# Optimization experiments

Measured on AMD Instinct MI355X. Metric: run time of the kernel, lower is better.

Reference implementation:

```python
"""Hybrid streaming-encoder trunk: 4 interleaved residual layers.

Layer i uses token mixer (i mod 2):
  0 -> chunked spatial-gating MLP (gMLP SGU, 128-position causal blocks, 16 channel groups)
  1 -> RWKV-7 time mixing (token shift, data-dependent decay, generalized delta-rule state)
Every layer is followed by a gated ConvFFN channel mixer (causal depthwise conv, width 3).
Pre-RMSNorm before every sub-layer, plain residual adds, one final RMSNorm.

Input  x: (BATCH, SEQ, D_MODEL) float32
Output  : (BATCH, SEQ, D_MODEL)
"""
import jax, jax.numpy as jnp
from jax import lax

D_MODEL = 1024
BATCH = 8
SEQ = 4096
DEPTH = 4

CHUNK = 64
N_MIXERS = 2
N_A_LAYERS = (DEPTH + 1) // 2
N_B_LAYERS = DEPTH // 2

SGU_CHUNK = 2 * CHUNK
SGU_HALF = D_MODEL
SGU_GROUPS = 16
SGU_GROUP_DIM = SGU_HALF // SGU_GROUPS

RWKV_HEAD_DIM = 64
RWKV_HEADS = D_MODEL // RWKV_HEAD_DIM
DECAY_LORA = 64
AAA_LORA = 64
GATE_LORA = 160
GN_EPS = 64e-5
N_SHIFT_MIX = 6

FFN_DIM = 2816
CONV_WIDTH = 3
RMS_EPS = 1e-6


def rms_norm(x, g):
    xf = x.astype(jnp.float32)
    y = xf * lax.rsqrt(jnp.mean(xf * xf, axis=-1, keepdims=True) + RMS_EPS)
    return (y * g.astype(jnp.float32)).astype(x.dtype)


def sgu_mixer(h, w_in, b_in, g_v, w_s, b_s, w_out):
    """gMLP spatial gating: out = (u * (W_s v + b)) W_out, W_s lower-triangular per 128-block."""
    B, S, _ = h.shape
    z = jax.nn.gelu(h @ w_in + b_in, approximate=False)
    u, v = jnp.split(z, 2, axis=-1)
    v = rms_norm(v, g_v)
    n_blk = S // SGU_CHUNK
    v = v.reshape(B, n_blk, SGU_CHUNK, SGU_GROUPS, SGU_GROUP_DIM)
    causal = jnp.tril(jnp.ones((SGU_CHUNK, SGU_CHUNK), dtype=bool))
    w_causal = jnp.where(causal[None], w_s, 0)
    v = jnp.einsum('gts,bnsgc->bntgc', w_causal, v) + b_s.T[None, None, :, :, None]
    y = u * v.reshape(B, S, SGU_HALF)
    return y @ w_out


def token_shift(x):
    return jnp.pad(x, ((0, 0), (1, 0), (0, 0)))[:, :-1]


def wkv7_scan(r, w, k, v, a, b):
    """S_t = S_{t-1} diag(w_t) + (S_{t-1} a_t) b_t^T + v_t k_t^T ; y_t = S_t r_t.
    All inputs (B,S,H,N) float32; state (B,H,N_v,N_k)."""
    B, S, H, N = r.shape

    def step(state, inp):
        r_t, w_t, k_t, v_t, a_t, b_t = inp
        sa = jnp.einsum('bhvk,bhk->bhv', state, a_t)
        state = (state * w_t[:, :, None, :]
                 + sa[..., None] * b_t[:, :, None, :]
                 + v_t[..., None] * k_t[:, :, None, :])
        y_t = jnp.einsum('bhvk,bhk->bhv', state, r_t)
        return state, y_t

    xs = tuple(jnp.swapaxes(t, 0, 1) for t in (r, w, k, v, a, b))
    s0 = jnp.zeros((B, H, N, N), jnp.float32)
    _, ys = lax.scan(step, s0, xs)
    return jnp.swapaxes(ys, 0, 1)


def rwkv7_mixer(h, mu, w_r, w_k, w_v, w_o, w0, w1, w2, a0, a1, a2,
                g1, g2, k_k, k_a, r_k, ln_w, ln_b):
    B, S, D = h.shape
    H, N = RWKV_HEADS, RWKV_HEAD_DIM
    f32 = jnp.float32
    xx = token_shift(h) - h
    xr = h + xx * mu[0]
    xw = h + xx * mu[1]
    xk = h + xx * mu[2]
    xv = h + xx * mu[3]
    xa = h + xx * mu[4]
    xg = h + xx * mu[5]
    r = xr @ w_r
    k = xk @ w_k
    v = xv @ w_v
    w = -jax.nn.softplus(-(w0 + jnp.tanh(xw @ w1) @ w2)) - 0.5
    a = jax.nn.sigmoid(a0 + (xa @ a1) @ a2)
    g = jax.nn.sigmoid(xg @ g1) @ g2

    def heads(t):
        return t.reshape(B, S, H, N).astype(f32)

    kk = heads(k * k_k)
    kk = kk * lax.rsqrt(jnp.maximum(jnp.sum(kk * kk, -1, keepdims=True), 1e-24))
    k = k * (1 + (a - 1) * k_a)
    r_h, k_h, v_h, a_h = heads(r), heads(k), heads(v), heads(a)
    decay = jnp.exp(-jnp.exp(heads(w)))
    y = wkv7_scan(r_h, decay, k_h, v_h, -kk, kk * a_h)
    mean = jnp.mean(y, -1, keepdims=True)
    var = jnp.mean(jnp.square(y - mean), -1, keepdims=True)
    y = ((y - mean) * lax.rsqrt(var + GN_EPS)).reshape(B, S, D)
    y = y * ln_w.astype(f32) + ln_b.astype(f32)
    bonus = jnp.sum(r_h * k_h * r_k.astype(f32), -1, keepdims=True) * v_h
    y = (y + bonus.reshape(B, S, D)).astype(h.dtype)
    return (y * g) @ w_o


def conv_ffn(h, w_up, conv_w, conv_b, w_down):
    """Gated MLP with causal depthwise conv (width 3) between up-projection and activation."""
    S = h.shape[1]
    z = h @ w_up
    zp = jnp.pad(z, ((0, 0), (CONV_WIDTH - 1, 0), (0, 0)))
    z = sum(zp[:, j:j + S] * conv_w[j] for j in range(CONV_WIDTH)) + conv_b
    gate, val = jnp.split(z, 2, axis=-1)
    return (jax.nn.silu(gate) * val) @ w_down


def setup_inputs(seed: int = 0) -> dict:
    key = jax.random.key(seed)
    ks = iter(jax.random.split(key, 40))
    f32 = jnp.float32

    def nrm(shape, scale):
        return jax.random.normal(next(ks), shape, f32) * scale

    def gain(shape):
        return 1.0 + 0.05 * jax.random.normal(next(ks), shape, f32)

    D, NA, NB = D_MODEL, N_A_LAYERS, N_B_LAYERS
    H2, F2 = 2 * SGU_HALF, 2 * FFN_DIM
    return {
        "x": nrm((BATCH, SEQ, D), 1.0),
        "norm_mix_g": gain((DEPTH, D)),
        "norm_ffn_g": gain((DEPTH, D)),
        "norm_final_g": gain((D,)),
        "sgu_w_in": nrm((NA, D, H2), D ** -0.5),
        "sgu_b_in": nrm((NA, H2), 0.02),
        "sgu_g_v": gain((NA, SGU_HALF)),
        "sgu_w_s": nrm((NA, SGU_GROUPS, SGU_CHUNK, SGU_CHUNK), 0.5 * SGU_CHUNK ** -0.5),
        "sgu_b_s": gain((NA, SGU_GROUPS, SGU_CHUNK)),
        "sgu_w_out": nrm((NA, SGU_HALF, D), SGU_HALF ** -0.5),
        "rwkv_mu": jax.random.uniform(next(ks), (NB, N_SHIFT_MIX, D), f32),
        "rwkv_w_r": nrm((NB, D, D), D ** -0.5),
        "rwkv_w_k": nrm((NB, D, D), D ** -0.5),
        "rwkv_w_v": nrm((NB, D, D), D ** -0.5),
        "rwkv_w_o": nrm((NB, D, D), D ** -0.5),
        "rwkv_w0": jax.random.uniform(next(ks), (NB, D), f32, minval=-6.0, maxval=-1.0),
        "rwkv_w1": nrm((NB, D, DECAY_LORA), 0.1 * D ** -0.5),
        "rwkv_w2": nrm((NB, DECAY_LORA, D), 0.1 * DECAY_LORA ** -0.5),
        "rwkv_a0": nrm((NB, D), 0.1),
        "rwkv_a1": nrm((NB, D, AAA_LORA), 0.1 * D ** -0.5),
        "rwkv_a2": nrm((NB, AAA_LORA, D), 0.1 * AAA_LORA ** -0.5),
        "rwkv_g1": nrm((NB, D, GATE_LORA), D ** -0.5),
        "rwkv_g2": nrm((NB, GATE_LORA, D), GATE_LORA ** -0.5),
        "rwkv_k_k": 0.85 + 0.05 * jax.random.normal(next(ks), (NB, D), f32),
        "rwkv_k_a": gain((NB, D)),
        "rwkv_r_k": nrm((NB, RWKV_HEADS, RWKV_HEAD_DIM), 0.1),
        "rwkv_ln_w": gain((NB, D)),
        "rwkv_ln_b": nrm((NB, D), 0.02),
        "ffn_w_up": nrm((DEPTH, D, F2), D ** -0.5),
        "ffn_conv_w": nrm((DEPTH, CONV_WIDTH, F2), CONV_WIDTH ** -0.5),
        "ffn_conv_b": nrm((DEPTH, F2), 0.02),
        "ffn_w_down": nrm((DEPTH, FFN_DIM, D), FFN_DIM ** -0.5),
    }


def reference(x, norm_mix_g, norm_ffn_g, norm_final_g,
              sgu_w_in, sgu_b_in, sgu_g_v, sgu_w_s, sgu_b_s, sgu_w_out,
              rwkv_mu, rwkv_w_r, rwkv_w_k, rwkv_w_v, rwkv_w_o,
              rwkv_w0, rwkv_w1, rwkv_w2, rwkv_a0, rwkv_a1, rwkv_a2,
              rwkv_g1, rwkv_g2, rwkv_k_k, rwkv_k_a, rwkv_r_k, rwkv_ln_w, rwkv_ln_b,
              ffn_w_up, ffn_conv_w, ffn_conv_b, ffn_w_down):
    h = x
    for i in range(DEPTH):
        hn = rms_norm(h, norm_mix_g[i])
        j = i // N_MIXERS
        if i % N_MIXERS == 0:
            h = h + sgu_mixer(hn, sgu_w_in[j], sgu_b_in[j], sgu_g_v[j],
                              sgu_w_s[j], sgu_b_s[j], sgu_w_out[j])
        else:
            h = h + rwkv7_mixer(hn, rwkv_mu[j], rwkv_w_r[j], rwkv_w_k[j], rwkv_w_v[j], rwkv_w_o[j],
                                rwkv_w0[j], rwkv_w1[j], rwkv_w2[j],
                                rwkv_a0[j], rwkv_a1[j], rwkv_a2[j],
                                rwkv_g1[j], rwkv_g2[j], rwkv_k_k[j], rwkv_k_a[j], rwkv_r_k[j],
                                rwkv_ln_w[j], rwkv_ln_b[j])
        h = h + conv_ffn(rms_norm(h, norm_ffn_g[i]), ffn_w_up[i], ffn_conv_w[i],
                         ffn_conv_b[i], ffn_w_down[i])
    return rms_norm(h, norm_final_g)
```

## Files before the change

### kernel.hip

```cpp
#include <hip/hip_runtime.h>
#include <hip/hip_cooperative_groups.h>
#include <cstdio>
#include <cstdint>
#include <cmath>
namespace cg = cooperative_groups;
#ifndef MK_PROBE
#define MK_PROBE 0
#endif
#ifndef MK_PROBE_SEL
#define MK_PROBE_SEL 0
#endif
namespace pg8 {
#define PG8_LAS __attribute__((address_space(3)))
typedef unsigned short bf16_t;
typedef short bf16x8 __attribute__((ext_vector_type(8)));
typedef float f32x4 __attribute__((ext_vector_type(4)));
typedef float f32x2 __attribute__((ext_vector_type(2)));
typedef unsigned u32x4 __attribute__((ext_vector_type(4)));
typedef unsigned u32x2 __attribute__((ext_vector_type(2)));
constexpr int BM = 256, BK = 64, HALF = 128, HTB = HALF * BK * 2  , STAGE_BYTES = 8 * HTB, NXCD = 8, WGM = 8;

__host__ __device__ __forceinline__ int lds_byte(int r, int c) { const int st = (r >> 4) * 2 + (c >> 5), rr = r & 15, cc = c & 31, ob = rr * 64 + cc * 2; return st * 1024 + (ob ^ (((ob >> 9) & 1) << 5)); }
__host__ __device__ __forceinline__ void stage_rc(int b, int& R, int& C) { const int st = b / 1024, sb = b % 1024, swz = sb ^ (((sb >> 9) & 1) << 5); R = (st >> 1) * 16 + swz / 64; C = (st & 1) * 32 + (swz % 64) / 2; }
__host__ __device__ __forceinline__ int perm32(int rho) { const int n = rho >> 4, i = rho & 15; return 8 * (i >> 2) + 4 * n + (i & 3); }

struct Unit { int pm, pn; };
struct Gemm { const bf16_t* A; const bf16_t* Bt; int M, N, K, lda; };

struct StaticOrder {
    int nM, nN, nwg, G, c;
    __host__ __device__ void init(int nM_, int N, int G_, int c_) { nM = nM_; nN = N / BM; nwg = nM * nN; G = G_; c = c_; }
    __host__ __device__ bool next(int i, Unit& u) const {
        const long L = (long)i * G + c; if (L >= nwg) return false;
        int wgid = (int)L; { const int q = nwg / NXCD, r = nwg % NXCD, xcd = wgid % NXCD, off = wgid / NXCD; wgid = (xcd < r ? xcd * (q + 1) : r * (q + 1) + (xcd - r) * q) + off; }
        const int nig = WGM * nN, gid = wgid / nig, fm = gid * WGM, gsz = (nM - fm) < WGM ? (nM - fm) : WGM;
        u.pm = fm + ((wgid % nig) % gsz); u.pn = (wgid % nig) / gsz; return true;
    }
};

__device__ __forceinline__ unsigned cvt_pk_bf16(float lo, float hi) { unsigned r; asm volatile("v_cvt_pk_bf16_f32 %0, %1, %2" : "=v"(r) : "v"(lo), "v"(hi)); return r; }
__device__ __forceinline__ f32x2 gelu_pk(f32x2 v) {
    const f32x2 av = __builtin_elementwise_abs(v), d = av * 0.2316418882f + 1.0f;
    f32x2 t; t.x = __builtin_amdgcn_rcpf(d.x); t.y = __builtin_amdgcn_rcpf(d.y);
// ... 79 lines not shown
        for (int a = 0; a < 2; ++a)
#pragma unroll
            for (int b = 0; b < 2; ++b)
#pragma unroll
                for (int m = 0; m < 4; ++m)
#pragma unroll
                    for (int n = 0; n < 2; ++n) acc[a][b][m][n] = (f32x4){0.f, 0.f, 0.f, 0.f};
        cur = nxt; cA = nA; cB = nB; ++ui;
        if constexpr (ALIGN_EPI) { if (wr == 1) PG8_BAR; }
    }
    PG8_WAIT_V(0);
    if constexpr (!ALIGN_EPI) { if (wr == 0) PG8_BAR; }
    PG8_BAR;
#undef PG8_ABASE
#undef PG8_KA
#undef PG8_SA
#undef PG8_SB
#undef PG8_STAGE
#undef PG8_LDA
#undef PG8_LDB
#undef PG8_MMA
#undef PG8_WAIT_V
#undef PG8_WAIT_L
#undef PG8_BAR
#undef PG8_SCHED
}
}
using pg8::bf16_t; using pg8::f32x4; using pg8::f32x2; using pg8::u32x4; using pg8::u32x2; using pg8::Unit; using pg8::cvt_pk_bf16;
#define LAS __attribute__((address_space(3)))
constexpr int BATCH = 8, SEQ = 4096, D = 1024, M = BATCH * SEQ, FF = 2816, FF2 = 5632;
constexpr int PADR = 8, SEQP = SEQ + PADR;
constexpr float RMS_EPS = 1e-6f, GN_EPS = 64e-5f;
constexpr size_t MiB = 1u << 20;
constexpr size_t WS_CTL = 0, CTL_BYTES = 16384;
constexpr size_t WS_WSTAT = 2 * MiB;
constexpr size_t WJ_IN = 0, WJ_OUT = 4 * MiB, WJ_RKV = 6 * MiB, WJ_L2WA = 20 * MiB, WJ_L2G = 20 * MiB + 512 * 1024, WJ_O = 21 * MiB, WJ_STRIDE = 23 * MiB;
constexpr size_t WS_WFFN = 48 * MiB;
constexpr size_t WS_WDOWN = WS_WFFN + 11 * MiB;
constexpr size_t WS_A = 67 * MiB;
constexpr size_t WS_P = 134 * MiB;
constexpr size_t P_R = WS_P, P_K = WS_P + 64 * MiB, P_V = WS_P + 128 * MiB, P_LW = WS_P + 192 * MiB, P_LA = WS_P + 256 * MiB, P_WA = WS_P + 320 * MiB, P_GL = WS_P + 328 * MiB;
constexpr size_t P_U = WS_P, P_SV = WS_P + 64 * MiB;
constexpr size_t P_Z = WS_P, P_ACT = WS_P + 176 * MiB;
constexpr size_t WS_PA = WS_P + 352 * MiB, WS_PB = WS_PA + 2 * MiB, WS_PV = WS_PB + 2 * MiB;
constexpr size_t WS_END = WS_PV + 2 * MiB;

struct Args {
    const float* in[32]; float* out; unsigned char* ws; int ph_lo, ph_hi;
};
enum { I_X = 0, I_NMIX, I_NFFN, I_NFIN, I_SWIN, I_SBIN, I_SGV, I_SWS, I_SBS, I_SWOUT, I_MU, I_WR, I_WK, I_WV, I_WO, I_W0, I_W1, I_W2, I_A0, I_A1, I_A2, I_G1, I_G2, I_KK, I_KA, I_RK, I_LNW, I_LNB, I_FUP, I_FCW, I_FCB, I_FDN };

__device__ __forceinline__ float bf2f(unsigned short b) { return __uint_as_float((unsigned)b << 16); }
__device__ __forceinline__ float bflo(unsigned w) { return __uint_as_float(w << 16); }
__device__ __forceinline__ float bfhi(unsigned w) { return __uint_as_float(w & 0xffff0000u); }
__device__ __forceinline__ float wave_sum(float v) {
#pragma unroll
    for (int o = 1; o < 64; o <<= 1) v += __shfl_xor(v, o);
    return v;
}
__device__ __forceinline__ float row_rstd(const float* P, int row) { const f32x4* p = (const f32x4*)(P + (size_t)row * 16); const f32x4 a = p[0], b = p[1], c = p[2], d = p[3];
    const float s = ((a.x + a.y) + (a.z + a.w)) + ((b.x + b.y) + (b.z + b.w)) + ((c.x + c.y) + (c.z + c.w)) + ((d.x + d.y) + (d.z + d.w)); return rsqrtf(s * (1.f / D) + RMS_EPS); }
__device__ __forceinline__ void row_rstd4(const float* P, int row0, int rstride, int lo, int hi, float (&rs)[4]) {
    f32x4 p[4][4];
#pragma unroll
    for (int m = 0; m < 4; ++m) { int r = row0 + m * rstride; r = r < lo ? lo : (r > hi ? hi : r); const f32x4* q = (const f32x4*)(P + (size_t)r * 16);
#pragma unroll
        for (int k = 0; k < 4; ++k) p[m][k] = q[k]; }
// ... 283 lines not shown
        for (int jj = 0; jj < 3; ++jj) { const int dt = 2 - jj; if (t - dt < 0) continue;
            const u32x4 zg = *(const u32x4*)(Z + (size_t)(ml - dt) * FF2 + f), zv = *(const u32x4*)(Z + (size_t)(ml - dt) * FF2 + FF + f);
            const float* wg = cw + (size_t)jj * FF2 + f; const float* wv = wg + FF;
            const unsigned zgw[4] = {zg.x, zg.y, zg.z, zg.w}, zvw[4] = {zv.x, zv.y, zv.z, zv.w};
#pragma unroll
            for (int e = 0; e < 4; ++e) { gsum[2 * e] += wg[2 * e] * bflo(zgw[e]); gsum[2 * e + 1] += wg[2 * e + 1] * bfhi(zgw[e]); vsum[2 * e] += wv[2 * e] * bflo(zvw[e]); vsum[2 * e + 1] += wv[2 * e + 1] * bfhi(zvw[e]); } }
        float o[8];
#pragma unroll
        for (int e = 0; e < 8; ++e) o[e] = gsum[e] * sigmoidf_(gsum[e]) * vsum[e];
        u32x4 w; w.x = cvt_pk_bf16(o[0], o[1]); w.y = cvt_pk_bf16(o[2], o[3]); w.z = cvt_pk_bf16(o[4], o[5]); w.w = cvt_pk_bf16(o[6], o[7]);
        *(u32x4*)(ACT + (size_t)ml * FF + f) = w;
    }
}

__device__ __forceinline__ void phase_rwkv_prep(const Ctx& c, CA a, int layer) {
    const float* ss = (const float*)(a->ws + WS_PA); const float* g = a->in[I_NMIX] + (size_t)layer * D;
    bf16_t* hn = (bf16_t*)(a->ws + WS_A);
    const int gw = c.bid * 8 + c.wave, NGW = c.G * 8;
    f32x4 gg[4];
#pragma unroll
    for (int j = 0; j < 4; ++j) gg[j] = *((const f32x4*)g + c.lane + 64 * j);
    for (int m = gw; m < M; m += NGW) {
        const float rs = row_rstd(ss, m);
        const f32x4* hr = (const f32x4*)(a->out + (size_t)m * D) + c.lane; const int prow = (m >> 12) * SEQP + PADR + (m & (SEQ - 1));
        u32x2* br = (u32x2*)(hn + (size_t)prow * D) + c.lane;
#pragma unroll
        for (int j = 0; j < 4; ++j) { const f32x4 v = hr[64 * j] * rs * gg[j]; u32x2 w; w.x = cvt_pk_bf16(v.x, v.y); w.y = cvt_pk_bf16(v.z, v.w); br[64 * j] = w; }
    }
    for (int r = gw; r < BATCH * PADR; r += NGW) { const int prow = (r / PADR) * SEQP + (r % PADR); u32x2* br = (u32x2*)(hn + (size_t)prow * D) + c.lane;
#pragma unroll
        for (int j = 0; j < 4; ++j) br[64 * j] = (u32x2){0u, 0u}; }
}

__device__ __forceinline__ f32x4 bf4lo(u32x4 w) { return (f32x4){bflo(w.x), bfhi(w.x), bflo(w.y), bfhi(w.y)}; }
__device__ __forceinline__ f32x4 bf4hi(u32x4 w) { return (f32x4){bflo(w.z), bfhi(w.z), bflo(w.w), bfhi(w.w)}; }
__device__ __forceinline__ float hsum4(f32x4 p) { return (p.x + p.y) + (p.z + p.w); }
__device__ __forceinline__ void phase_scan(const Ctx& c, CA a, int j, int rp_out) {
    LAS float* BIG = (LAS float*)c.lds; LAS float* VB = BIG + 2 * 5 * 2048; LAS float* YB = VB + 3 * 2048; LAS float* BON = YB + 2 * 2048;
    bf16_t* R = (bf16_t*)(a->ws + P_R); const bf16_t* Kb = (const bf16_t*)(a->ws + P_K); const bf16_t* Vb = (const bf16_t*)(a->ws + P_V);
    const bf16_t* LWb = (const bf16_t*)(a->ws + P_LW); const bf16_t* LAb = (const bf16_t*)(a->ws + P_LA); const bf16_t* Gb = (const bf16_t*)(a->ws + WS_A);
    const bool cons = c.tid < 256;
    constexpr int NCH = SEQ / 32;
    for (int unit = c.bid; unit < BATCH * 16; unit += c.G) {
        const int b = unit >> 4, hh = unit & 15;
        __syncthreads();
        if (cons) {
            const int rp = c.tid >> 3, q = c.tid & 7;
            f32x4 S00 = (f32x4){0.f, 0.f, 0.f, 0.f}, S01 = S00, S10 = S00, S11 = S00;
            __builtin_amdgcn_s_setprio(2);
            __syncthreads();
            for (int i = 0; i <= NCH; ++i) {
                if (i < NCH) {
                    const LAS float* bg = BIG + (i & 1) * 5 * 2048 + 8 * q;
                    const LAS f32x4* pw = (const LAS f32x4*)bg; const LAS f32x4* pa = (const LAS f32x4*)(bg + 2048); const LAS f32x4* pb = (const LAS f32x4*)(bg + 2 * 2048);
                    const LAS f32x4* pk = (const LAS f32x4*)(bg + 3 * 2048); const LAS f32x4* pr = (const LAS f32x4*)(bg + 4 * 2048);
                    const LAS float* pv = VB + (i % 3) * 2048 + 2 * rp; LAS float* py = YB + (i & 1) * 2048 + 2 * rp;
                    f32x4 a0v = pa[0], a1v = pa[1], w0v = pw[0], w1v = pw[1], b0v = pb[0], b1v = pb[1], k0v = pk[0], k1v = pk[1], r0v = pr[0], r1v = pr[1];
                    f32x2 vv = *(const LAS f32x2*)pv;
#pragma unroll 2
                    for (int t = 0; t < 32; ++t) {
                        const int tn = (t + 1) & 31;
                        const f32x4 na0 = pa[tn * 16], na1 = pa[tn * 16 + 1], nw0 = pw[tn * 16], nw1 = pw[tn * 16 + 1], nb0 = pb[tn * 16], nb1 = pb[tn * 16 + 1],
                                    nk0 = pk[tn * 16], nk1 = pk[tn * 16 + 1], nr0 = pr[tn * 16], nr1 = pr[tn * 16 + 1];
                        const f32x2 nvv = *(const LAS f32x2*)(pv + tn * 64);
                        const float sa0 = sum8(hsum4(S00 * a0v + S01 * a1v)), sa1 = sum8(hsum4(S10 * a0v + S11 * a1v));
                        S00 = S00 * w0v + sa0 * b0v + vv.x * k0v; S01 = S01 * w1v + sa0 * b1v + vv.x * k1v;
                        S10 = S10 * w0v + sa1 * b0v + vv.y * k0v; S11 = S11 * w1v + sa1 * b1v + vv.y * k1v;
                        const float y0 = sum8(hsum4(S00 * r0v + S01 * r1v)), y1 = sum8(hsum4(S10 * r0v + S11 * r1v));
                        if (q == 0) *(LAS f32x2*)(py + t * 64) = (f32x2){y0, y1};
                        a0v = na0; a1v = na1; w0v = nw0; w1v = nw1; b0v = nb0; b1v = nb1; k0v = nk0; k1v = nk1; r0v = nr0; r1v = nr1; vv = nvv;
                    }
                }
                __syncthreads();
            }
            __builtin_amdgcn_s_setprio(0);
        } else {
            const int pt = c.tid - 256, st = pt >> 3, sc = (pt & 7) * 8, ch = hh * 64 + sc;
            const float* pp = a->in[I_W0] + (size_t)j * D + ch; const f32x4 w0a = *(const f32x4*)pp, w0b = *(const f32x4*)(pp + 4);
            pp = a->in[I_A0] + (size_t)j * D + ch; const f32x4 a0a = *(const f32x4*)pp, a0b = *(const f32x4*)(pp + 4);
            pp = a->in[I_KK] + (size_t)j * D + ch; const f32x4 kka = *(const f32x4*)pp, kkb = *(const f32x4*)(pp + 4);
            pp = a->in[I_KA] + (size_t)j * D + ch; const f32x4 kaa = *(const f32x4*)pp, kab = *(const f32x4*)(pp + 4);
            pp = a->in[I_RK] + (size_t)j * D + ch; const f32x4 rka = *(const f32x4*)pp, rkb = *(const f32x4*)(pp + 4);
            pp = a->in[I_LNW] + (size_t)j * D + ch; const f32x4 lwa = *(const f32x4*)pp, lwb = *(const f32x4*)(pp + 4);
            pp = a->in[I_LNB] + (size_t)j * D + ch; const f32x4 lba = *(const f32x4*)pp, lbb = *(const f32x4*)(pp + 4);
            const size_t gbase = ((size_t)b * SEQ + st) * D + ch;
            u32x4 qr = *(const u32x4*)(R + gbase), qk = *(const u32x4*)(Kb + gbase), qv = *(const u32x4*)(Vb + gbase), qlw = *(const u32x4*)(LWb + gbase), qla = *(const u32x4*)(LAb + gbase), qg = qr;
#define SCAN_STAGE(n) { \
                f32x4 rr[2] = {bf4lo(qr), bf4hi(qr)}, kk_[2] = {bf4lo(qk), bf4hi(qk)}, vv_[2] = {bf4lo(qv), bf4hi(qv)}, lw_[2] = {bf4lo(qlw), bf4hi(qlw)}, la_[2] = {bf4lo(qla), bf4hi(qla)}; \
                const f32x4 w0_[2] = {w0a, w0b}, a0_[2] = {a0a, a0b}, kkp_[2] = {kka, kkb}, kap_[2] = {kaa, kab}, rkp_[2] = {rka, rkb}; \
                f32x4 dec[2], av[2], kn[2], kp[2]; float n2 = 0.f, bon = 0.f; \
                _Pragma("unroll") for (int h2 = 0; h2 < 2; ++h2) _Pragma("unroll") for (int e = 0; e < 4; ++e) { \
                    const float xw = -(w0_[h2][e] + lw_[h2][e]); const float sp = xw > 20.f ? xw : __logf(1.f + __expf(xw)); \
                    dec[h2][e] = __expf(-__expf(-sp - 0.5f)); av[h2][e] = __builtin_amdgcn_rcpf(1.f + __expf(-(a0_[h2][e] + la_[h2][e]))); \
                    kn[h2][e] = kk_[h2][e] * kkp_[h2][e]; n2 += kn[h2][e] * kn[h2][e]; \
                    kp[h2][e] = kk_[h2][e] * (1.f + (av[h2][e] - 1.f) * kap_[h2][e]); bon += rr[h2][e] * kp[h2][e] * rkp_[h2][e]; } \
                n2 = sum8(n2); bon = sum8(bon); const float inv = rsqrtf(fmaxf(n2, 1e-24f)); \
                LAS float* bg = BIG + ((n) & 1) * 5 * 2048 + st * 64 + sc; \
                _Pragma("unroll") for (int h2 = 0; h2 < 2; ++h2) { const f32x4 kq = kn[h2] * inv; \
                    *(LAS f32x4*)(bg + 4 * h2) = dec[h2]; *(LAS f32x4*)(bg + 2048 + 4 * h2) = -kq; *(LAS f32x4*)(bg + 2 * 2048 + 4 * h2) = kq * av[h2]; \
                    *(LAS f32x4*)(bg + 3 * 2048 + 4 * h2) = kp[h2]; *(LAS f32x4*)(bg + 4 * 2048 + 4 * h2) = rr[h2]; \
                    *(LAS f32x4*)(VB + ((n) % 3) * 2048 + st * 64 + sc + 4 * h2) = vv_[h2]; } \
                if ((pt & 7) == 0) BON[((n) % 3) * 32 + st] = bon; }
#define SCAN_LOAD(n) { const size_t go = gbase + (size_t)(n) * 32 * D; qr = *(const u32x4*)(R + go); qk = *(const u32x4*)(Kb + go); qv = *(const u32x4*)(Vb + go); qlw = *(const u32x4*)(LWb + go); qla = *(const u32x4*)(LAb + go); }
            SCAN_STAGE(0)
            SCAN_LOAD(1)
            __syncthreads();
            for (int i = 0; i <= NCH; ++i) {
                u32x4 nr = qr, nk = qk, nv = qv, nlw = qlw, nla = qla, ng = qg;
                if (i + 2 < NCH) { const size_t go = gbase + (size_t)(i + 2) * 32 * D; nr = *(const u32x4*)(R + go); nk = *(const u32x4*)(Kb + go); nv = *(const u32x4*)(Vb + go); nlw = *(const u32x4*)(LWb + go); nla = *(const u32x4*)(LAb + go); }
                if (i < NCH) ng = *(const u32x4*)(Gb + gbase + (size_t)i * 32 * D);
                if (i >= 1) {
                    const int n = i - 1; const LAS float* yp = YB + (n & 1) * 2048 + st * 64 + sc; const LAS float* vp = VB + (n % 3) * 2048 + st * 64 + sc;
                    const f32x4 y0 = *(const LAS f32x4*)yp, y1 = *(const LAS f32x4*)(yp + 4), v0 = *(const LAS f32x4*)vp, v1 = *(const LAS f32x4*)(vp + 4); const float bon = BON[(n % 3) * 32 + st];
                    const float mean = sum8(hsum4(y0) + hsum4(y1)) * (1.f / 64.f); const f32x4 d0 = y0 - mean, d1 = y1 - mean;
                    const float rstd = rsqrtf(sum8(hsum4(d0 * d0) + hsum4(d1 * d1)) * (1.f / 64.f) + GN_EPS);
                    const f32x4 o0 = (d0 * rstd * lwa + lba + bon * v0) * bf4lo(qg), o1 = (d1 * rstd * lwb + lbb + bon * v1) * bf4hi(qg);
                    u32x4 w; w.x = cvt_pk_bf16(o0.x, o0.y); w.y = cvt_pk_bf16(o0.z, o0.w); w.z = cvt_pk_bf16(o1.x, o1.y); w.w = cvt_pk_bf16(o1.z, o1.w);
                    *(u32x4*)((rp_out ? (bf16_t*)(a->ws + P_LW) : R) + gbase + (size_t)n * 32 * D) = w;
                }
                qg = ng;
                if (i + 1 < NCH) { SCAN_STAGE(i + 1) qr = nr; qk = nk; qv = nv; qlw = nlw; qla = nla; }
                __syncthreads();
            }
#undef SCAN_STAGE
#undef SCAN_LOAD
        }
    }
}

__device__ __forceinline__ void phase_final(const Ctx& c, CA a) {
    const float* ss = (const float*)(a->ws + WS_PA); const float* g = a->in[I_NFIN];
    const int gw = c.bid * 8 + c.wave, NGW = c.G * 8;
    f32x4 gg[4];
#pragma unroll
    for (int j = 0; j < 4; ++j) gg[j] = *((const f32x4*)g + c.lane + 64 * j);
    for (int m = gw; m < M; m += NGW) {
        const float rs = row_rstd(ss, m);
        f32x4* hr = (f32x4*)(a->out + (size_t)m * D) + c.lane;
#pragma unroll
        for (int j = 0; j < 4; ++j) hr[64 * j] = hr[64 * j] * rs * gg[j];
    }
}

#define XB_TMO      128
#define XB_XCNT(j)  (256  + 64 * (j))
#define XB_XSUB(j)  (1280 + 64 * (j))
#define XB_XGEN(j)  (2304 + 64 * (j))
#define XB_TOP      3328
#define XB_TOPGEN   3392
#define XCD_BAR_WORDS 3456
#define XB_SPIN_CAP (1u << 18)

__device__ __forceinline__ unsigned xb_ld(unsigned* p)              { return __hip_atomic_load(p, __ATOMIC_RELAXED, __HIP_MEMORY_SCOPE_AGENT); }
__device__ __forceinline__ unsigned xb_add(unsigned* p, unsigned v) { return __hip_atomic_fetch_add(p, v, __ATOMIC_RELAXED, __HIP_MEMORY_SCOPE_AGENT); }
__device__ __forceinline__ unsigned xb_xcc_id() { return (unsigned)__builtin_amdgcn_s_getreg((3 << 11) | 20) & 0xFu; }
#define XB_SPIN(cond, bar) do { unsigned _sp = 0; while (cond) { __builtin_amdgcn_s_sleep(1); \
    if ((++_sp & 255u) == 0u) { if (xb_ld(&(bar)[XB_TMO])) break; if (_sp > XB_SPIN_CAP) { atomicAdd(&(bar)[XB_TMO], 1u); break; } } } } while (0)

struct XcdBarrier {
// ... 63 lines not shown
    volatile LAS unsigned* xst = (volatile LAS unsigned*)((LAS unsigned char*)lds_raw + 131072 + 64);
    if (tid_ < 2) xst[tid_] = 0u;
    __syncthreads();
    const XcdBarrier xbar = xcd_barrier_post((unsigned*)(a_.ws + WS_CTL), xst);
    CA a = (CA)__builtin_amdgcn_kernarg_segment_ptr();
    const int ph_lo = a_.ph_lo, ph_hi = a_.ph_hi;
    for (int p = ph_lo; p < ph_hi; ++p) {
        if (!phase_active(p)) continue;
        const int PL = (p - 1) / SLOTS, PS = (p - 1) % SLOTS; (void)PL; (void)PS;
        const int nrep = (MK_PROBE && p < NPH - 1 && (MK_PROBE_SEL)) ? 2 : 1;
        for (int rp = 0; rp < nrep; ++rp) {
        if (rp) cg::this_grid().sync();
        asm volatile("" : "+s"(a), "+s"(bid_), "+s"(G_)); asm volatile("" : "+v"(tid_));
        Ctx c; c.lds = (LAS unsigned char*)lds_raw; c.tid = tid_; c.lane = c.tid & 63; c.wave = __builtin_amdgcn_readfirstlane(c.tid >> 6); c.G = G_; c.bid = bid_;
        bf16_t* regA = (bf16_t*)(a->ws + WS_A);
        if (p == 0) phase_prologue(c, a);
        else if (p == NPH - 1) phase_final(c, a);
        else {
            const int layer = (p - 1) / SLOTS, s = (p - 1) % SLOTS, j = layer >> 1;
            unsigned char* wj = a->ws + WS_WSTAT + (size_t)j * WJ_STRIDE;
            float* ss_mix = (float*)(a->ws + WS_PA); float* ss_ffn = (float*)(a->ws + WS_PB); float* ss_next = ss_mix;
            if (s < 5 && !(layer & 1)) {
                if (s == 0) {
                    pg8::Gemm g{regA, (const bf16_t*)(wj + WJ_IN), M, 2048, D, D}; pg8::StaticOrder S; S.init(M / 256, 2048, c.G, c.bid);
                    EpiSguIn E{(bf16_t*)(a->ws + P_U), (bf16_t*)(a->ws + P_SV), ss_mix, a->in[I_SBIN] + (size_t)j * 2048, (float*)(a->ws + WS_PV)};
                    pg8::gemm_phase<EpiSguIn, pg8::StaticOrder, 0, false, true>(c.lds, c.tid, g, S, E);
                } else if (s == 1) { phase_ffn_weights(c, a, layer); phase_sgu_spatial(c, a, j, rp); }
                else {
                    pg8::Gemm g{(const bf16_t*)(a->ws + P_U), (const bf16_t*)(wj + WJ_OUT), M, D, D, D}; pg8::StaticOrder S; S.init(M / 256, D, c.G, c.bid);
                    EpiResid E{a->out, regA, ss_ffn};
                    pg8::gemm_phase<EpiResid, pg8::StaticOrder, 0, false, true>(c.lds, c.tid, g, S, E);
                }
            } else if (s < 5) {
                if (s == 0) phase_rwkv_prep(c, a, layer);
                else if (s == 1) {
                    pg8::Gemm g{regA, (const bf16_t*)(wj + WJ_RKV), M, 3584, 2048, D}; pg8::StaticOrder S; S.init(M / 256, 3584, c.G, c.bid);
                    EpiRkv E{(bf16_t*)(a->ws + P_R), (bf16_t*)(a->ws + P_WA), (bf16_t*)(a->ws + P_GL)};
                    pg8::gemm_phase<EpiRkv, pg8::StaticOrder, 1, true, true>(c.lds, c.tid, g, S, E);
                } else if (s == 2) {
                    { int kq = 128; asm volatile("" : "+s"(kq)); pg8::Gemm g{(const bf16_t*)(a->ws + P_WA), (const bf16_t*)(wj + WJ_L2WA), M, 2048, kq, kq}; pg8::StaticOrder S; S.init(M / 256, 2048, c.G, c.bid);
                      EpiStore<false> E{(bf16_t*)(a->ws + P_LW), D, 2, (size_t)M * D, nullptr};
                      pg8::gemm_phase<EpiStore<false>, pg8::StaticOrder, 0, false, true>(c.lds, c.tid, g, S, E); }
                    asm volatile("" : "+s"(a), "+s"(c.bid), "+s"(c.G), "+s"(wj)); asm volatile("" : "+v"(c.tid));
                    { int kq = 256; asm volatile("" : "+s"(kq)); pg8::Gemm g{(const bf16_t*)(a->ws + P_GL), (const bf16_t*)(wj + WJ_L2G), M, D, kq, kq}; pg8::StaticOrder S; S.init(M / 256, D, c.G, c.bid);
                      EpiStore<false> E{regA, D, 2, 0, nullptr};
                      pg8::gemm_phase<EpiStore<false>, pg8::StaticOrder, 0, false, true>(c.lds, c.tid, g, S, E); }
                } else if (s == 3) { if (c.bid >= 128) { Ctx c2 = c; c2.bid = c.bid - 128; c2.G = c.G - 128; phase_ffn_weights(c2, a, layer); if (layer == 1) phase_static_weights(c2, a, 1); } else phase_scan(c, a, j, rp); }
                else {
                    pg8::Gemm g{(const bf16_t*)(a->ws + P_R), (const bf16_t*)(wj + WJ_O), M, D, D, D}; pg8::StaticOrder S; S.init(M / 256, D, c.G, c.bid);
                    EpiResid E{a->out, regA, ss_ffn};
                    pg8::gemm_phase<EpiResid, pg8::StaticOrder, 0, false, true>(c.lds, c.tid, g, S, E);
                }
            }
            else if (s == 6) {
                pg8::Gemm g{regA - 2 * D, (const bf16_t*)(a->ws + WS_WFFN), M, FF2, D, D}; pg8::StaticOrder S; S.init(133, FF2, c.G, c.bid);
                EpiFfnUp E{(bf16_t*)(a->ws + P_ACT), ss_ffn, a->in[I_FCW] + (size_t)layer * 3 * FF2, a->in[I_FCB] + (size_t)layer * FF2};
                pg8::gemm_phase<EpiFfnUp, pg8::StaticOrder, 2, false, true>(c.lds, c.tid, g, S, E);
            }
            else {
                pg8::Gemm g{(const bf16_t*)(a->ws + P_ACT), (const bf16_t*)(a->ws + WS_WDOWN), M, D, FF, FF}; pg8::StaticOrder S; S.init(M / 256, D, c.G, c.bid);
                EpiResid E{a->out, regA, ss_next};
                pg8::gemm_phase<EpiResid, pg8::StaticOrder, 0, false, true>(c.lds, c.tid, g, S, E);
            }
        }
        }
        if (p + 1 < ph_hi) { if (p == 0) cg::this_grid().sync(); else xcd_barrier(xbar); }
    }
}

constexpr int LDS_BYTES = 147456;
#ifndef MK_ONE_LAUNCH
#define MK_ONE_LAUNCH 1
#endif
extern "C" void kernel_launch(void* const* d_in, const int* in_sizes, int n_in, void* d_out, int out_size, void* d_ws, size_t ws_size, hipStream_t stream) {
    static int grid = 0;
    if (grid == 0) {
        if (n_in != 32 || out_size != M * D || ws_size < WS_END) { fprintf(stderr, "kernel_launch: unexpected shapes (n_in %d out %d ws %zu, need %zu)\n", n_in, out_size, ws_size, (size_t)WS_END); grid = -1; return; }
        int dev = 0, cus = 0, per_cu = 0;
        (void)hipGetDevice(&dev); (void)hipDeviceGetAttribute(&cus, hipDeviceAttributeMultiprocessorCount, dev);
        if (hipFuncSetAttribute((const void*)mk_fwd, hipFuncAttributeMaxDynamicSharedMemorySize, LDS_BYTES) != hipSuccess) { fprintf(stderr, "kernel_launch: hipFuncSetAttribute failed\n"); grid = -1; return; }
// ... 20 lines not shown
```

Measured before the change: 7.098 ms.

## Split RWKV scan heads across block pairs with cross-block group-norm stat exchange

The WKV7 scan previously used 128 blocks, one per (batch, head), each holding the full 64x64 state, while the other blocks converted FFN weights. It now uses all 256 blocks: each block owns half of the value rows of one head, halving the per-thread state and serial work per step. The two halves exchange per-timestep group-norm partial mean and M2 through tagged global slots with spin-waits. The FFN weight preparation moves into the earlier prep stage. This adds inter-block polling latency, assumes exactly 256 co-resident blocks (otherwise the scan returns early), and uses a bounded spin that could silently give wrong results on timeout.

```diff
diff --git a/kernel.hip b/kernel.hip
--- a/kernel.hip
+++ b/kernel.hip
@@ -9,6 +9,9 @@
 #endif
 #ifndef MK_PROBE_SEL
 #define MK_PROBE_SEL 0
+#endif
+#ifndef MK_PROBE_MODE
+#define MK_PROBE_MODE 1
 #endif
 namespace pg8 {
 #define PG8_LAS __attribute__((address_space(3)))
@@ -154,7 +157,7 @@
 constexpr int PADR = 8, SEQP = SEQ + PADR;
 constexpr float RMS_EPS = 1e-6f, GN_EPS = 64e-5f;
 constexpr size_t MiB = 1u << 20;
-constexpr size_t WS_CTL = 0, CTL_BYTES = 16384;
+constexpr size_t WS_CTL = 0, CTL_BYTES = 2048 * 1024, WS_XS = 1 * MiB;
 constexpr size_t WS_WSTAT = 2 * MiB;
 constexpr size_t WJ_IN = 0, WJ_OUT = 4 * MiB, WJ_RKV = 6 * MiB, WJ_L2WA = 20 * MiB, WJ_L2G = 20 * MiB + 512 * 1024, WJ_O = 21 * MiB, WJ_STRIDE = 23 * MiB;
 constexpr size_t WS_WFFN = 48 * MiB;
@@ -504,99 +507,114 @@
         for (int j = 0; j < 4; ++j) br[64 * j] = (u32x2){0u, 0u}; }
 }
 
+__device__ __forceinline__ f32x4 bf4(u32x2 w) { return (f32x4){bflo(w.x), bfhi(w.x), bflo(w.y), bfhi(w.y)}; }
+__device__ __forceinline__ float hsum4(f32x4 p) { return (p.x + p.y) + (p.z + p.w); }
+__device__ __forceinline__ float sum16(float v) { v = sum8(v); v += dpp_f<0x140>(v); return v; }
 __device__ __forceinline__ f32x4 bf4lo(u32x4 w) { return (f32x4){bflo(w.x), bfhi(w.x), bflo(w.y), bfhi(w.y)}; }
 __device__ __forceinline__ f32x4 bf4hi(u32x4 w) { return (f32x4){bflo(w.z), bfhi(w.z), bflo(w.w), bfhi(w.w)}; }
-__device__ __forceinline__ float hsum4(f32x4 p) { return (p.x + p.y) + (p.z + p.w); }
 __device__ __forceinline__ void phase_scan(const Ctx& c, CA a, int j, int rp_out) {
-    LAS float* BIG = (LAS float*)c.lds; LAS float* VB = BIG + 2 * 5 * 2048; LAS float* YB = VB + 3 * 2048; LAS float* BON = YB + 2 * 2048;
+    constexpr int CH = 32, NCH = SEQ / CH, VSZ = CH * 64, YSZ = CH * 32;
+    LAS float* BIG = (LAS float*)c.lds; LAS float* VB = BIG + 2 * 5 * VSZ; LAS float* YB = VB + 4 * VSZ; LAS float* BON = YB + 3 * YSZ;
     bf16_t* R = (bf16_t*)(a->ws + P_R); const bf16_t* Kb = (const bf16_t*)(a->ws + P_K); const bf16_t* Vb = (const bf16_t*)(a->ws + P_V);
     const bf16_t* LWb = (const bf16_t*)(a->ws + P_LW); const bf16_t* LAb = (const bf16_t*)(a->ws + P_LA); const bf16_t* Gb = (const bf16_t*)(a->ws + WS_A);
+    if (c.G != 256) return;
+    const int unit = c.bid, b = unit >> 5, hh = (unit >> 1) & 15, half = unit & 1;
+    unsigned long long* slot_own = (unsigned long long*)(a->ws + WS_XS) + (size_t)(j * 256 + unit) * 256; const unsigned long long* slot_par = (const unsigned long long*)(a->ws + WS_XS) + (size_t)(j * 256 + (unit ^ 1)) * 256;
     const bool cons = c.tid < 256;
-    constexpr int NCH = SEQ / 32;
-    for (int unit = c.bid; unit < BATCH * 16; unit += c.G) {
-        const int b = unit >> 4, hh = unit & 15;
+    __syncthreads();
+    if (cons) {
+        const int rp = c.tid >> 3, q = c.tid & 7, row = 32 * half + rp;
+        f32x4 S0 = (f32x4){0.f, 0.f, 0.f, 0.f}, S1 = S0;
+        __builtin_amdgcn_s_setprio(2);
         __syncthreads();
-        if (cons) {
-            const int rp = c.tid >> 3, q = c.tid & 7;
-            f32x4 S00 = (f32x4){0.f, 0.f, 0.f, 0.f}, S01 = S00, S10 = S00, S11 = S00;
-            __builtin_amdgcn_s_setprio(2);
+        for (int i = 0; i <= NCH + 1; ++i) {
+            if (i < NCH) {
+                const LAS float* bg = BIG + (i & 1) * 5 * VSZ + 8 * q;
+                const LAS f32x4* pw = (const LAS f32x4*)bg; const LAS f32x4* pa = (const LAS f32x4*)(bg + VSZ); const LAS f32x4* pb = (const LAS f32x4*)(bg + 2 * VSZ);
+                const LAS f32x4* pk = (const LAS f32x4*)(bg + 3 * VSZ); const LAS f32x4* pr = (const LAS f32x4*)(bg + 4 * VSZ);
+                const LAS float* pv = VB + (i & 3) * VSZ + row; LAS float* py = YB + (i % 3) * YSZ + rp;
+                f32x4 a0v = pa[0], a1v = pa[1], w0v = pw[0], w1v = pw[1], b0v = pb[0], b1v = pb[1], k0v = pk[0], k1v = pk[1], r0v = pr[0], r1v = pr[1];
+                float vv = pv[0];
+#pragma unroll 2
+                for (int t = 0; t < CH; ++t) {
+                    const int tn = (t + 1) & (CH - 1);
+                    const f32x4 na0 = pa[tn * 16], na1 = pa[tn * 16 + 1], nw0 = pw[tn * 16], nw1 = pw[tn * 16 + 1], nb0 = pb[tn * 16], nb1 = pb[tn * 16 + 1],
+                                nk0 = pk[tn * 16], nk1 = pk[tn * 16 + 1], nr0 = pr[tn * 16], nr1 = pr[tn * 16 + 1];
+                    const float nvv = pv[tn * 64];
+                    const float sa = sum8(hsum4(S0 * a0v + S1 * a1v));
+                    S0 = S0 * w0v + sa * b0v + vv * k0v; S1 = S1 * w1v + sa * b1v + vv * k1v;
+                    const float y = sum8(hsum4(S0 * r0v + S1 * r1v));
+                    if (q == 0) py[t * 32] = y;
+                    a0v = na0; a1v = na1; w0v = nw0; w1v = nw1; b0v = nb0; b1v = nb1; k0v = nk0; k1v = nk1; r0v = nr0; r1v = nr1; vv = nvv;
+                }
+            }
             __syncthreads();
-            for (int i = 0; i <= NCH; ++i) {
-                if (i < NCH) {
-                    const LAS float* bg = BIG + (i & 1) * 5 * 2048 + 8 * q;
-                    const LAS f32x4* pw = (const LAS f32x4*)bg; const LAS f32x4* pa = (const LAS f32x4*)(bg + 2048); const LAS f32x4* pb = (const LAS f32x4*)(bg + 2 * 2048);
-                    const LAS f32x4* pk = (const LAS f32x4*)(bg + 3 * 2048); const LAS f32x4* pr = (const LAS f32x4*)(bg + 4 * 2048);
-                    const LAS float* pv = VB + (i % 3) * 2048 + 2 * rp; LAS float* py = YB + (i & 1) * 2048 + 2 * rp;
-                    f32x4 a0v = pa[0], a1v = pa[1], w0v = pw[0], w1v = pw[1], b0v = pb[0], b1v = pb[1], k0v = pk[0], k1v = pk[1], r0v = pr[0], r1v = pr[1];
-                    f32x2 vv = *(const LAS f32x2*)pv;
-#pragma unroll 2
-                    for (int t = 0; t < 32; ++t) {
-                        const int tn = (t + 1) & 31;
-                        const f32x4 na0 = pa[tn * 16], na1 = pa[tn * 16 + 1], nw0 = pw[tn * 16], nw1 = pw[tn * 16 + 1], nb0 = pb[tn * 16], nb1 = pb[tn * 16 + 1],
-                                    nk0 = pk[tn * 16], nk1 = pk[tn * 16 + 1], nr0 = pr[tn * 16], nr1 = pr[tn * 16 + 1];
-                        const f32x2 nvv = *(const LAS f32x2*)(pv + tn * 64);
-                        const float sa0 = sum8(hsum4(S00 * a0v + S01 * a1v)), sa1 = sum8(hsum4(S10 * a0v + S11 * a1v));
-                        S00 = S00 * w0v + sa0 * b0v + vv.x * k0v; S01 = S01 * w1v + sa0 * b1v + vv.x * k1v;
-                        S10 = S10 * w0v + sa1 * b0v + vv.y * k0v; S11 = S11 * w1v + sa1 * b1v + vv.y * k1v;
-                        const float y0 = sum8(hsum4(S00 * r0v + S01 * r1v)), y1 = sum8(hsum4(S10 * r0v + S11 * r1v));
-                        if (q == 0) *(LAS f32x2*)(py + t * 64) = (f32x2){y0, y1};
-                        a0v = na0; a1v = na1; w0v = nw0; w1v = nw1; b0v = nb0; b1v = nb1; k0v = nk0; k1v = nk1; r0v = nr0; r1v = nr1; vv = nvv;
-                    }
-                }
-                __syncthreads();
+        }
+        __builtin_amdgcn_s_setprio(0);
+    } else {
+        const int pt = c.tid - 256, st = pt >> 3, l8 = pt & 7, sc = l8 * 8, ch = hh * 64 + sc;
+        const float* pp = a->in[I_W0] + (size_t)j * D + ch; const f32x4 w0a = *(const f32x4*)pp, w0b = *(const f32x4*)(pp + 4);
+        pp = a->in[I_A0] + (size_t)j * D + ch; const f32x4 a0a = *(const f32x4*)pp, a0b = *(const f32x4*)(pp + 4);
+        pp = a->in[I_KK] + (size_t)j * D + ch; const f32x4 kka = *(const f32x4*)pp, kkb = *(const f32x4*)(pp + 4);
+        pp = a->in[I_KA] + (size_t)j * D + ch; const f32x4 kaa = *(const f32x4*)pp, kab = *(const f32x4*)(pp + 4);
+        pp = a->in[I_RK] + (size_t)j * D + ch; const f32x4 rka = *(const f32x4*)pp, rkb = *(const f32x4*)(pp + 4);
+        const int oc = 4 * l8, cho = hh * 64 + 32 * half + oc;
+        const f32x4 lnw = *(const f32x4*)(a->in[I_LNW] + (size_t)j * D + cho), lnb = *(const f32x4*)(a->in[I_LNB] + (size_t)j * D + cho);
+        const size_t gbase = ((size_t)b * SEQ + st) * D + ch, obase = ((size_t)b * SEQ + st) * D + cho;
+        u32x4 qr = *(const u32x4*)(R + gbase), qk = *(const u32x4*)(Kb + gbase), qv = *(const u32x4*)(Vb + gbase), qlw = *(const u32x4*)(LWb + gbase), qla = *(const u32x4*)(LAb + gbase);
+        u32x2 qg = (u32x2){0u, 0u};
+#define SCAN_STAGE(n) { \
+            f32x4 rr[2] = {bf4lo(qr), bf4hi(qr)}, kk_[2] = {bf4lo(qk), bf4hi(qk)}, vv_[2] = {bf4lo(qv), bf4hi(qv)}, lw_[2] = {bf4lo(qlw), bf4hi(qlw)}, la_[2] = {bf4lo(qla), bf4hi(qla)}; \
+            const f32x4 w0_[2] = {w0a, w0b}, a0_[2] = {a0a, a0b}, kkp_[2] = {kka, kkb}, kap_[2] = {kaa, kab}, rkp_[2] = {rka, rkb}; \
+            f32x4 dec[2], av[2], kn[2], kp[2]; float n2 = 0.f, bon = 0.f; \
+            _Pragma("unroll") for (int h2 = 0; h2 < 2; ++h2) _Pragma("unroll") for (int e = 0; e < 4; ++e) { \
+                const float xw = -(w0_[h2][e] + lw_[h2][e]); const float sp = xw > 20.f ? xw : __logf(1.f + __expf(xw)); \
+                dec[h2][e] = __expf(-__expf(-sp - 0.5f)); av[h2][e] = __builtin_amdgcn_rcpf(1.f + __expf(-(a0_[h2][e] + la_[h2][e]))); \
+                kn[h2][e] = kk_[h2][e] * kkp_[h2][e]; n2 += kn[h2][e] * kn[h2][e]; \
+                kp[h2][e] = kk_[h2][e] * (1.f + (av[h2][e] - 1.f) * kap_[h2][e]); bon += rr[h2][e] * kp[h2][e] * rkp_[h2][e]; } \
+            n2 = sum8(n2); bon = sum8(bon); const float inv = rsqrtf(fmaxf(n2, 1e-24f)); \
+            LAS float* bg = BIG + ((n) & 1) * 5 * VSZ + st * 64 + sc; \
+            _Pragma("unroll") for (int h2 = 0; h2 < 2; ++h2) { const f32x4 kq = kn[h2] * inv; \
+                *(LAS f32x4*)(bg + 4 * h2) = dec[h2]; *(LAS f32x4*)(bg + VSZ + 4 * h2) = -kq; *(LAS f32x4*)(bg + 2 * VSZ + 4 * h2) = kq * av[h2]; \
+                *(LAS f32x4*)(bg + 3 * VSZ + 4 * h2) = kp[h2]; *(LAS f32x4*)(bg + 4 * VSZ + 4 * h2) = rr[h2]; \
+                *(LAS f32x4*)(VB + ((n) & 3) * VSZ + st * 64 + sc + 4 * h2) = vv_[h2]; } \
+            if (l8 == 0) BON[((n) & 3) * CH + st] = bon; }
+#define SCAN_YSTATS(n) \
+            const f32x4 y = *(const LAS f32x4*)(YB + ((n) % 3) * YSZ + st * 32 + oc); \
+            const float mh = sum8(hsum4(y)) * (1.f / 32.f); const f32x4 d = y - mh; const float m2h = sum8(hsum4(d * d));
+        SCAN_STAGE(0)
+        { const size_t go = gbase + (size_t)CH * D; qr = *(const u32x4*)(R + go); qk = *(const u32x4*)(Kb + go); qv = *(const u32x4*)(Vb + go); qlw = *(const u32x4*)(LWb + go); qla = *(const u32x4*)(LAb + go); }
+        __syncthreads();
+        for (int i = 0; i <= NCH + 1; ++i) {
+            unsigned long long pw0 = 0ull, pw1 = 0ull; const unsigned long long* pp_ = slot_par + (((i - 2) & 3) * CH + st) * 2;
+            if (i >= 2) { pw0 = __hip_atomic_load(pp_, __ATOMIC_RELAXED, __HIP_MEMORY_SCOPE_AGENT); pw1 = __hip_atomic_load(pp_ + 1, __ATOMIC_RELAXED, __HIP_MEMORY_SCOPE_AGENT); }
+            if (i >= 1 && i <= NCH) {
+                const int n = i - 1;
+                SCAN_YSTATS(n)
+                if (l8 == 0) { const unsigned long long tg = (unsigned long long)(unsigned)(n + 1) << 32; unsigned long long* sp_ = slot_own + ((n & 3) * CH + st) * 2;
+                    __hip_atomic_store(sp_, tg | __float_as_uint(mh), __ATOMIC_RELAXED, __HIP_MEMORY_SCOPE_AGENT); __hip_atomic_store(sp_ + 1, tg | __float_as_uint(m2h), __ATOMIC_RELAXED, __HIP_MEMORY_SCOPE_AGENT); }
             }
-            __builtin_amdgcn_s_setprio(0);
-        } else {
-            const int pt = c.tid - 256, st = pt >> 3, sc = (pt & 7) * 8, ch = hh * 64 + sc;
-            const float* pp = a->in[I_W0] + (size_t)j * D + ch; const f32x4 w0a = *(const f32x4*)pp, w0b = *(const f32x4*)(pp + 4);
-            pp = a->in[I_A0] + (size_t)j * D + ch; const f32x4 a0a = *(const f32x4*)pp, a0b = *(const f32x4*)(pp + 4);
-            pp = a->in[I_KK] + (size_t)j * D + ch; const f32x4 kka = *(const f32x4*)pp, kkb = *(const f32x4*)(pp + 4);
-            pp = a->in[I_KA] + (size_t)j * D + ch; const f32x4 kaa = *(const f32x4*)pp, kab = *(const f32x4*)(pp + 4);
-            pp = a->in[I_RK] + (size_t)j * D + ch; const f32x4 rka = *(const f32x4*)pp, rkb = *(const f32x4*)(pp + 4);
-            pp = a->in[I_LNW] + (size_t)j * D + ch; const f32x4 lwa = *(const f32x4*)pp, lwb = *(const f32x4*)(pp + 4);
-            pp = a->in[I_LNB] + (size_t)j * D + ch; const f32x4 lba = *(const f32x4*)pp, lbb = *(const f32x4*)(pp + 4);
-            const size_t gbase = ((size_t)b * SEQ + st) * D + ch;
-            u32x4 qr = *(const u32x4*)(R + gbase), qk = *(const u32x4*)(Kb + gbase), qv = *(const u32x4*)(Vb + gbase), qlw = *(const u32x4*)(LWb + gbase), qla = *(const u32x4*)(LAb + gbase), qg = qr;
-#define SCAN_STAGE(n) { \
-                f32x4 rr[2] = {bf4lo(qr), bf4hi(qr)}, kk_[2] = {bf4lo(qk), bf4hi(qk)}, vv_[2] = {bf4lo(qv), bf4hi(qv)}, lw_[2] = {bf4lo(qlw), bf4hi(qlw)}, la_[2] = {bf4lo(qla), bf4hi(qla)}; \
-                const f32x4 w0_[2] = {w0a, w0b}, a0_[2] = {a0a, a0b}, kkp_[2] = {kka, kkb}, kap_[2] = {kaa, kab}, rkp_[2] = {rka, rkb}; \
-                f32x4 dec[2], av[2], kn[2], kp[2]; float n2 = 0.f, bon = 0.f; \
-                _Pragma("unroll") for (int h2 = 0; h2 < 2; ++h2) _Pragma("unroll") for (int e = 0; e < 4; ++e) { \
-                    const float xw = -(w0_[h2][e] + lw_[h2][e]); const float sp = xw > 20.f ? xw : __logf(1.f + __expf(xw)); \
-                    dec[h2][e] = __expf(-__expf(-sp - 0.5f)); av[h2][e] = __builtin_amdgcn_rcpf(1.f + __expf(-(a0_[h2][e] + la_[h2][e]))); \
-                    kn[h2][e] = kk_[h2][e] * kkp_[h2][e]; n2 += kn[h2][e] * kn[h2][e]; \
-                    kp[h2][e] = kk_[h2][e] * (1.f + (av[h2][e] - 1.f) * kap_[h2][e]); bon += rr[h2][e] * kp[h2][e] * rkp_[h2][e]; } \
-                n2 = sum8(n2); bon = sum8(bon); const float inv = rsqrtf(fmaxf(n2, 1e-24f)); \
-                LAS float* bg = BIG + ((n) & 1) * 5 * 2048 + st * 64 + sc; \
-                _Pragma("unroll") for (int h2 = 0; h2 < 2; ++h2) { const f32x4 kq = kn[h2] * inv; \
-                    *(LAS f32x4*)(bg + 4 * h2) = dec[h2]; *(LAS f32x4*)(bg + 2048 + 4 * h2) = -kq; *(LAS f32x4*)(bg + 2 * 2048 + 4 * h2) = kq * av[h2]; \
-                    *(LAS f32x4*)(bg + 3 * 2048 + 4 * h2) = kp[h2]; *(LAS f32x4*)(bg + 4 * 2048 + 4 * h2) = rr[h2]; \
-                    *(LAS f32x4*)(VB + ((n) % 3) * 2048 + st * 64 + sc + 4 * h2) = vv_[h2]; } \
-                if ((pt & 7) == 0) BON[((n) % 3) * 32 + st] = bon; }
-#define SCAN_LOAD(n) { const size_t go = gbase + (size_t)(n) * 32 * D; qr = *(const u32x4*)(R + go); qk = *(const u32x4*)(Kb + go); qv = *(const u32x4*)(Vb + go); qlw = *(const u32x4*)(LWb + go); qla = *(const u32x4*)(LAb + go); }
-            SCAN_STAGE(0)
-            SCAN_LOAD(1)
+            u32x4 nr = qr, nk = qk, nv = qv, nlw = qlw, nla = qla; u32x2 ng = qg;
+            if (i + 2 < NCH) { const size_t go = gbase + (size_t)(i + 2) * CH * D; nr = *(const u32x4*)(R + go); nk = *(const u32x4*)(Kb + go); nv = *(const u32x4*)(Vb + go); nlw = *(const u32x4*)(LWb + go); nla = *(const u32x4*)(LAb + go); }
+            if (i >= 1 && i <= NCH) ng = *(const u32x2*)(Gb + obase + (size_t)(i - 1) * CH * D);
+            if (i + 1 < NCH) { SCAN_STAGE(i + 1) }
+            if (i >= 2) {
+                const int n = i - 2; const unsigned tag = (unsigned)(n + 1); unsigned sp = 0;
+                while ((unsigned)(pw0 >> 32) != tag) { __builtin_amdgcn_s_sleep(1); if (++sp > (1u << 18)) break; pw0 = __hip_atomic_load(pp_, __ATOMIC_RELAXED, __HIP_MEMORY_SCOPE_AGENT); }
+                while ((unsigned)(pw1 >> 32) != tag) { __builtin_amdgcn_s_sleep(1); if (++sp > (1u << 18)) break; pw1 = __hip_atomic_load(pp_ + 1, __ATOMIC_RELAXED, __HIP_MEMORY_SCOPE_AGENT); }
+                const float mp = __uint_as_float((unsigned)pw0), m2p = __uint_as_float((unsigned)pw1);
+                SCAN_YSTATS(n)
+                const float mean = 0.5f * (mh + mp), dm = mh - mp; const float rstd = rsqrtf((m2h + m2p + 16.f * dm * dm) * (1.f / 64.f) + GN_EPS);
+                const f32x4 v = *(const LAS f32x4*)(VB + (n & 3) * VSZ + st * 64 + 32 * half + oc); const float bon = BON[(n & 3) * CH + st];
+                const f32x4 o = ((y - mean) * rstd * lnw + lnb + bon * v) * bf4(qg);
+                u32x2 w; w.x = cvt_pk_bf16(o.x, o.y); w.y = cvt_pk_bf16(o.z, o.w);
+                *(u32x2*)(R + obase + (size_t)n * CH * D) = w;
+            }
+            qg = ng; qr = nr; qk = nk; qv = nv; qlw = nlw; qla = nla;
             __syncthreads();
-            for (int i = 0; i <= NCH; ++i) {
-                u32x4 nr = qr, nk = qk, nv = qv, nlw = qlw, nla = qla, ng = qg;
-                if (i + 2 < NCH) { const size_t go = gbase + (size_t)(i + 2) * 32 * D; nr = *(const u32x4*)(R + go); nk = *(const u32x4*)(Kb + go); nv = *(const u32x4*)(Vb + go); nlw = *(const u32x4*)(LWb + go); nla = *(const u32x4*)(LAb + go); }
-                if (i < NCH) ng = *(const u32x4*)(Gb + gbase + (size_t)i * 32 * D);
-                if (i >= 1) {
-                    const int n = i - 1; const LAS float* yp = YB + (n & 1) * 2048 + st * 64 + sc; const LAS float* vp = VB + (n % 3) * 2048 + st * 64 + sc;
-                    const f32x4 y0 = *(const LAS f32x4*)yp, y1 = *(const LAS f32x4*)(yp + 4), v0 = *(const LAS f32x4*)vp, v1 = *(const LAS f32x4*)(vp + 4); const float bon = BON[(n % 3) * 32 + st];
-                    const float mean = sum8(hsum4(y0) + hsum4(y1)) * (1.f / 64.f); const f32x4 d0 = y0 - mean, d1 = y1 - mean;
-                    const float rstd = rsqrtf(sum8(hsum4(d0 * d0) + hsum4(d1 * d1)) * (1.f / 64.f) + GN_EPS);
-                    const f32x4 o0 = (d0 * rstd * lwa + lba + bon * v0) * bf4lo(qg), o1 = (d1 * rstd * lwb + lbb + bon * v1) * bf4hi(qg);
-                    u32x4 w; w.x = cvt_pk_bf16(o0.x, o0.y); w.y = cvt_pk_bf16(o0.z, o0.w); w.z = cvt_pk_bf16(o1.x, o1.y); w.w = cvt_pk_bf16(o1.z, o1.w);
-                    *(u32x4*)((rp_out ? (bf16_t*)(a->ws + P_LW) : R) + gbase + (size_t)n * 32 * D) = w;
-                }
-                qg = ng;
-                if (i + 1 < NCH) { SCAN_STAGE(i + 1) qr = nr; qk = nk; qv = nv; qlw = nlw; qla = nla; }
-                __syncthreads();
-            }
+        }
 #undef SCAN_STAGE
-#undef SCAN_LOAD
-        }
+#undef SCAN_YSTATS
     }
 }
 
@@ -726,7 +744,7 @@
                     pg8::gemm_phase<EpiResid, pg8::StaticOrder, 0, false, true>(c.lds, c.tid, g, S, E);
                 }
             } else if (s < 5) {
-                if (s == 0) phase_rwkv_prep(c, a, layer);
+                if (s == 0) { phase_rwkv_prep(c, a, layer); phase_ffn_weights(c, a, layer); if (layer == 1) phase_static_weights(c, a, 1); }
                 else if (s == 1) {
                     pg8::Gemm g{regA, (const bf16_t*)(wj + WJ_RKV), M, 3584, 2048, D}; pg8::StaticOrder S; S.init(M / 256, 3584, c.G, c.bid);
                     EpiRkv E{(bf16_t*)(a->ws + P_R), (bf16_t*)(a->ws + P_WA), (bf16_t*)(a->ws + P_GL)};
@@ -739,7 +757,7 @@
                     { int kq = 256; asm volatile("" : "+s"(kq)); pg8::Gemm g{(const bf16_t*)(a->ws + P_GL), (const bf16_t*)(wj + WJ_L2G), M, D, kq, kq}; pg8::StaticOrder S; S.init(M / 256, D, c.G, c.bid);
                       EpiStore<false> E{regA, D, 2, 0, nullptr};
                       pg8::gemm_phase<EpiStore<false>, pg8::StaticOrder, 0, false, true>(c.lds, c.tid, g, S, E); }
-                } else if (s == 3) { if (c.bid >= 128) { Ctx c2 = c; c2.bid = c.bid - 128; c2.G = c.G - 128; phase_ffn_weights(c2, a, layer); if (layer == 1) phase_static_weights(c2, a, 1); } else phase_scan(c, a, j, rp); }
+                } else if (s == 3) phase_scan(c, a, j, 0);
                 else {
                     pg8::Gemm g{(const bf16_t*)(a->ws + P_R), (const bf16_t*)(wj + WJ_O), M, D, D, D}; pg8::StaticOrder S; S.init(M / 256, D, c.G, c.bid);
                     EpiResid E{a->out, regA, ss_ffn};
```

Measured after the change: 6.960 ms. No clear change (-1.9%).
